# Performance work log

Measured on AMD Instinct MI355X. Metric: run time of the kernel, lower is better.

Reference implementation:

```python
"""Hybrid YOCO-style decoder trunk: DEPTH//2 chunked causal gMLP (spatial-gating) layers, then DEPTH-DEPTH//2 multi-head latent attention layers that all read one shared K/V.

Shared K/V: the compressed latent, the rotary key, and the per-head keys and values are computed once from the residual stream after the last gMLP layer.
Conditioning: every sub-layer (and the shared K/V path) is modulated by an adaLN shift/scale, and each residual add uses an adaLN gate from c.

Inputs:  x (BATCH, SEQ, D_MODEL) float32, c (BATCH, D_MODEL) float32, plus the weights.
Output:  (BATCH, SEQ, D_MODEL).
"""
import jax, jax.numpy as jnp
from jax import lax

D_MODEL = 2048
BATCH = 4
SEQ = 8192
DEPTH = 4

N_A_LAYERS = DEPTH // 2
N_B_LAYERS = DEPTH - N_A_LAYERS
GM_WIDTH = 2 * D_MODEL
GM_GROUPS = 16
GM_GROUP_DIM = GM_WIDTH // GM_GROUPS
CHUNK = 128
N_HEADS = 16
QK_NOPE_DIM = 128
QK_ROPE_DIM = 64
V_HEAD_DIM = 128
Q_LORA_RANK = 512
KV_LORA_RANK = 512
ATTN_WIDTH = N_HEADS * V_HEAD_DIM
ROPE_THETA = 10000.0
Q_BLOCK = 128
EPS = 1e-6


def rms_norm(x, g):
    xf = x.astype(jnp.float32)
    y = xf * lax.rsqrt(jnp.mean(xf * xf, axis=-1, keepdims=True) + EPS)
    return (y * g.astype(jnp.float32)).astype(x.dtype)


def layer_norm(x, g, b):
    xf = x.astype(jnp.float32)
    mu = jnp.mean(xf, axis=-1, keepdims=True)
    xc = xf - mu
    y = xc * lax.rsqrt(jnp.mean(xc * xc, axis=-1, keepdims=True) + EPS)
    return (y * g.astype(jnp.float32) + b.astype(jnp.float32)).astype(x.dtype)


def ada_mod(c, w, b):
    return (jax.nn.silu(c) @ w + b)[:, None, :]


def rope_tables(seq_len):
    pos = jnp.arange(seq_len, dtype=jnp.float32)
    inv_freq = ROPE_THETA ** (-jnp.arange(0, QK_ROPE_DIM, 2, dtype=jnp.float32) / QK_ROPE_DIM)
    ang = pos[:, None] * inv_freq[None, :]
    return jnp.cos(ang), jnp.sin(ang)


def apply_rope(x, cos, sin):
    xf = x.astype(jnp.float32)
    x1, x2 = jnp.split(xf, 2, axis=-1)
    return jnp.concatenate([x1 * cos - x2 * sin, x2 * cos + x1 * sin], axis=-1).astype(x.dtype)


def gmlp_mixer(h, w_in, ln_g, ln_b, w_s, b_s, w_out):
    B, S, _ = h.shape
    u, v, z = jnp.split(h @ w_in, 3, axis=-1)
    u = jax.nn.gelu(u)
    v = layer_norm(jax.nn.gelu(v), ln_g, ln_b)
    causal = jnp.tril(jnp.ones((CHUNK, CHUNK), dtype=bool))
    ws = jnp.where(causal, w_s, 0.0).astype(v.dtype)
    vc = v.reshape(B, S // CHUNK, CHUNK, GM_GROUPS, GM_GROUP_DIM)
    mixed = jnp.einsum('gts,bnsgc->bntgc', ws, vc) + b_s.T[None, None, :, :, None].astype(v.dtype)
    y = u * mixed.reshape(B, S, GM_WIDTH) * jax.nn.silu(z)
    return y @ w_out


def mla_shared_kv(h, w_dkv, g_kva, w_ukv, g_kn, g_kr, cos, sin):
    B, S, _ = h.shape
    c_kv, k_r = jnp.split(h @ w_dkv, [KV_LORA_RANK], axis=-1)
    c_kv = rms_norm(c_kv, g_kva)
    kv = (c_kv @ w_ukv).reshape(B, S, N_HEADS, QK_NOPE_DIM + V_HEAD_DIM)
    k_nope, v = jnp.split(kv, [QK_NOPE_DIM], axis=-1)
    k_nope = rms_norm(k_nope, g_kn)
    k_rope = apply_rope(rms_norm(k_r, g_kr), cos, sin)
    return k_nope, k_rope, v


def causal_block_attention(q_nope, q_rope, k_nope, k_rope, v):
    B, S, H, _ = q_nope.shape
    nb = S // Q_BLOCK
    scale = (QK_NOPE_DIM + QK_ROPE_DIM) ** -0.5
    qn = q_nope.reshape(B, nb, Q_BLOCK, H, QK_NOPE_DIM).transpose(1, 0, 2, 3, 4)
    qr = q_rope.reshape(B, nb, Q_BLOCK, H, QK_ROPE_DIM).transpose(1, 0, 2, 3, 4)
    k_pos = jnp.arange(S)

    def block(args):
        qn_b, qr_b, i = args
        s = (jnp.einsum('bqhd,bkhd->bhqk', qn_b, k_nope)
             + jnp.einsum('bqhr,bkr->bhqk', qr_b, k_rope)).astype(jnp.float32) * scale
        q_pos = i * Q_BLOCK + jnp.arange(Q_BLOCK)
        s = jnp.where(k_pos[None, :] <= q_pos[:, None], s, -jnp.inf)
        p = jax.nn.softmax(s, axis=-1).astype(v.dtype)
        return jnp.einsum('bhqk,bkhd->bqhd', p, v)

    o = lax.map(block, (qn, qr, jnp.arange(nb)))
    return o.transpose(1, 0, 2, 3, 4).reshape(B, S, H, V_HEAD_DIM)


def mla_mixer(h, k_nope, k_rope, v, w_in, g_qa, w_uq, g_qn, g_qr, w_out, cos, sin):
    B, S, _ = h.shape
    c_q, z = jnp.split(h @ w_in, [Q_LORA_RANK], axis=-1)
    q = (rms_norm(c_q, g_qa) @ w_uq).reshape(B, S, N_HEADS, QK_NOPE_DIM + QK_ROPE_DIM)
    q_nope, q_rope = jnp.split(q, [QK_NOPE_DIM], axis=-1)
    q_nope = rms_norm(q_nope, g_qn)
    q_rope = apply_rope(rms_norm(q_rope, g_qr), cos[:, None, :], sin[:, None, :])
    o = causal_block_attention(q_nope, q_rope, k_nope, k_rope, v)
    y = o.reshape(B, S, ATTN_WIDTH) * jax.nn.silu(z)
    return y @ w_out


def setup_inputs(seed: int = 0) -> dict:
    key = jax.random.key(seed)
    ks = iter(jax.random.split(key, 32))
    D = D_MODEL

    def nrm(shape, std):
        return std * jax.random.normal(next(ks), shape, jnp.float32)

    return {
        "x": nrm((BATCH, SEQ, D), 1.0),
        "c": nrm((BATCH, D), 1.0),
        "ada_w": nrm((DEPTH, D, 3 * D), 0.5 * D ** -0.5),
        "ada_b": nrm((DEPTH, 3 * D), 0.02),
        "norm_g": 1.0 + nrm((DEPTH, D), 0.02),
        "a_w_in": nrm((N_A_LAYERS, D, 3 * GM_WIDTH), D ** -0.5),
        "a_ln_g": 1.0 + nrm((N_A_LAYERS, GM_WIDTH), 0.02),
        "a_ln_b": nrm((N_A_LAYERS, GM_WIDTH), 0.02),
        "a_w_s": nrm((N_A_LAYERS, GM_GROUPS, CHUNK, CHUNK), CHUNK ** -0.5),
        "a_b_s": 1.0 + nrm((N_A_LAYERS, GM_GROUPS, CHUNK), 0.1),
        "a_w_out": nrm((N_A_LAYERS, GM_WIDTH, D), GM_WIDTH ** -0.5),
        "kv_ada_w": nrm((D, 2 * D), 0.5 * D ** -0.5),
        "kv_ada_b": nrm((2 * D,), 0.02),
        "kv_norm_g": 1.0 + nrm((D,), 0.02),
        "kv_w_dkv": nrm((D, KV_LORA_RANK + QK_ROPE_DIM), D ** -0.5),
        "kv_g_kva": 1.0 + nrm((KV_LORA_RANK,), 0.02),
        "kv_w_ukv": nrm((KV_LORA_RANK, N_HEADS * (QK_NOPE_DIM + V_HEAD_DIM)), KV_LORA_RANK ** -0.5),
        "kv_g_kn": 1.0 + nrm((QK_NOPE_DIM,), 0.02),
        "kv_g_kr": 1.0 + nrm((QK_ROPE_DIM,), 0.02),
        "b_w_in": nrm((N_B_LAYERS, D, Q_LORA_RANK + ATTN_WIDTH), D ** -0.5),
        "b_g_qa": 1.0 + nrm((N_B_LAYERS, Q_LORA_RANK), 0.02),
        "b_w_uq": nrm((N_B_LAYERS, Q_LORA_RANK, N_HEADS * (QK_NOPE_DIM + QK_ROPE_DIM)), Q_LORA_RANK ** -0.5),
        "b_g_qn": 1.0 + nrm((N_B_LAYERS, QK_NOPE_DIM), 0.02),
        "b_g_qr": 1.0 + nrm((N_B_LAYERS, QK_ROPE_DIM), 0.02),
        "b_w_out": nrm((N_B_LAYERS, ATTN_WIDTH, D), ATTN_WIDTH ** -0.5),
    }


def reference(x, c, ada_w, ada_b, norm_g, a_w_in, a_ln_g, a_ln_b, a_w_s, a_b_s, a_w_out,
              kv_ada_w, kv_ada_b, kv_norm_g, kv_w_dkv, kv_g_kva, kv_w_ukv, kv_g_kn, kv_g_kr,
              b_w_in, b_g_qa, b_w_uq, b_g_qn, b_g_qr, b_w_out):
    cos, sin = rope_tables(x.shape[1])
    k_nope = k_rope = v = None
    for i in range(DEPTH):
        if i == N_A_LAYERS:
            kv_shift, kv_scale = jnp.split(ada_mod(c, kv_ada_w, kv_ada_b), 2, axis=-1)
            h_kv = rms_norm(x, kv_norm_g) * (1.0 + kv_scale) + kv_shift
            k_nope, k_rope, v = mla_shared_kv(h_kv, kv_w_dkv, kv_g_kva, kv_w_ukv, kv_g_kn, kv_g_kr, cos, sin)
        shift, scale, gate = jnp.split(ada_mod(c, ada_w[i], ada_b[i]), 3, axis=-1)
        h = rms_norm(x, norm_g[i]) * (1.0 + scale) + shift
        if i < N_A_LAYERS:
            out = gmlp_mixer(h, a_w_in[i], a_ln_g[i], a_ln_b[i], a_w_s[i], a_b_s[i], a_w_out[i])
        else:
            j = i - N_A_LAYERS
            out = mla_mixer(h, k_nope, k_rope, v, b_w_in[j], b_g_qa[j], b_w_uq[j], b_g_qn[j],
                            b_g_qr[j], b_w_out[j], cos, sin)
        x = x + gate * out
    return x
```

## Files before the change

kernel.hip:

```cpp
#include <hip/hip_runtime.h>
#include <hip/hip_cooperative_groups.h>
#include <cstdio>
#include <cstdint>
namespace cg = cooperative_groups;

#ifndef PHSEL
#define PHSEL 0xFFFF
#endif
#ifndef REP_ATTN
#define REP_ATTN 1
#endif
#ifndef REP_MIX
#define REP_MIX 1
#endif
#ifndef REP_AIN
#define REP_AIN 1
#endif
#ifndef REP_GEMM
#define REP_GEMM 1
#endif
#ifndef REP_LIGHT
#define REP_LIGHT 1
#endif
#ifndef MK_SINGLE
// ... 83 lines not shown
        __builtin_amdgcn_fence(__ATOMIC_RELEASE, "agent");
        const unsigned old = __hip_atomic_fetch_add(bar + 64 * (1 + g), 1u, __ATOMIC_RELAXED, __HIP_MEMORY_SCOPE_AGENT);
        if (old + 1u == cnt * epoch) {
            __builtin_amdgcn_fence(__ATOMIC_ACQ_REL, "agent");
            __hip_atomic_fetch_add(bar, 1u, __ATOMIC_RELAXED, __HIP_MEMORY_SCOPE_AGENT);
        }
        while (__hip_atomic_load(bar, __ATOMIC_RELAXED, __HIP_MEMORY_SCOPE_AGENT) < ngrp * epoch) __builtin_amdgcn_s_sleep(1);
        __builtin_amdgcn_fence(__ATOMIC_ACQUIRE, "agent");
    }
    __syncthreads();
}

namespace pg8 {
constexpr int BM = 256, BK = 64, HALF = 128, HTB = HALF * BK * 2, STAGE_BYTES = 8 * HTB, NXCD = 8, WGM = 8;
__host__ __device__ __forceinline__ int lds_byte(int r, int c) { const int st = (r >> 4) * 2 + (c >> 5), rr = r & 15, cc = c & 31, ob = rr * 64 + cc * 2; return st * 1024 + (ob ^ (((ob >> 9) & 1) << 5)); }
__host__ __device__ __forceinline__ void stage_rc(int b, int& R, int& C) { const int st = b / 1024, sb = b % 1024, swz = sb ^ (((sb >> 9) & 1) << 5); R = (st >> 1) * 16 + swz / 64; C = (st & 1) * 32 + (swz % 64) / 2; }
__host__ __device__ __forceinline__ int perm32(int rho) { const int n = rho >> 4, i = rho & 15; return 8 * (i >> 2) + 4 * n + (i & 3); }
struct Unit { int pm, pn; };
struct Gemm { const bf16_t* A; const bf16_t* Bt; int M, N, K; int a_rs; size_t a_kstep; };
struct StaticOrder {
    int nM, nN, nwg, G, c, wgm;
    __host__ __device__ void init(int M, int N, int G_, int c_, int wgm_) { nM = M / BM; nN = N / BM; nwg = nM * nN; G = G_; c = c_; wgm = wgm_; }
    __host__ __device__ bool next(int i, Unit& u) const {
        const long L = (long)i * G + c; if (L >= nwg) return false;
        int wgid = (int)L; { const int q = nwg / NXCD, r = nwg % NXCD, xcd = wgid % NXCD, off = wgid / NXCD; wgid = (xcd < r ? xcd * (q + 1) : r * (q + 1) + (xcd - r) * q) + off; }
        const int nig = wgm * nN, gid = wgid / nig, fm = gid * wgm, gsz = (nM - fm) < wgm ? (nM - fm) : wgm;
        u.pm = fm + ((wgid % nig) % gsz); u.pn = (wgid % nig) / gsz; return true;
    }
    __device__ __forceinline__ void a_ready(const Unit&) const {}
    __device__ __forceinline__ void done(const Unit&) const {}
};

template <class Epi, class Sched>
__device__ __forceinline__ void gemm_phase(const int TID, LAS unsigned char* lds, const Gemm g, const Sched& S, const Epi& E) {
    const int tid = TID, wid = __builtin_amdgcn_readfirstlane(tid >> 6), lane = tid & 63, wr = wid >> 2, wc = wid & 3, fr = lane & 15, fq = lane >> 4;
    const int K = g.K, nt = K / BK;
    unsigned voffA[2], voffB[2];
#pragma unroll
    for (int i = 0; i < 2; ++i) { int R, C; stage_rc(tid * 16 + i * 8192, R, C); const int Rb = Epi::PERM ? ((R & ~31) + perm32(R & 31)) : R;
        voffA[i] = (unsigned)(R * g.a_rs + C) * 2u; voffB[i] = (unsigned)(Rb * K + C) * 2u; }
    const size_t kstep = (size_t)(BK * 2), kstepA = g.a_kstep;
    const size_t hstep = (size_t)HALF * K * 2, hstepA = (size_t)HALF * g.a_rs * 2;
    const size_t tstep = 2 * hstep, tstepA = 2 * hstepA;
    const unsigned ldsw = (unsigned)wid * 1024u;
    const int aoff = lds_byte(wr * 64 + fr, fq * 8), boff = lds_byte(wc * 32 + fr, fq * 8);
#define PG8_SA(b, h) (((b) * 2 + (h)) * HTB)
#define PG8_SB(b, h) ((4 + (b) * 2 + (h)) * HTB)
// ... 234 lines not shown
                        float r[8];
#pragma unroll
                        for (int n = 0; n < 2; ++n)
#pragma unroll
                            for (int i = 0; i < 4; ++i) r[4 * n + i] = silu_f(acc[ai][bj][m][n][i]);
                        *(u32x4*)(Z + row * 2048 + col) = pack8f(r);
                    }
                }
        }
    }
};
struct EpiScaled {
    static constexpr bool PERM = true;
    bf16_t* O; int ldc; const float* ssq;
    __device__ __forceinline__ void operator()(const f32x4 (&acc)[2][2][4][2], const Unit& u, int wr, int wc, int fr_, int fq_) const {
        int fr = fr_, fq = fq_; asm volatile("" : "+v"(fr), "+v"(fq));
        const int row0 = u.pm * 256 + wr * 64 + fr;
#pragma unroll
        for (int ai = 0; ai < 2; ++ai)
#pragma unroll
            for (int m = 0; m < 4; ++m) {
                const size_t row = (size_t)(row0 + ai * 128 + m * 16);
                const f32x4 a = *(const f32x4*)(ssq + row * 8), b = *(const f32x4*)(ssq + row * 8 + 4);
                const float rs = rsqrtf((a[0] + a[1] + a[2] + a[3] + b[0] + b[1] + b[2] + b[3]) * (1.0f / 512.0f) + EPS);
#pragma unroll
                for (int bj = 0; bj < 2; ++bj) {
                    const int col = u.pn * 256 + bj * 128 + wc * 32 + 8 * fq;
                    float r[8];
#pragma unroll
                    for (int n = 0; n < 2; ++n)
#pragma unroll
                        for (int i = 0; i < 4; ++i) r[4 * n + i] = acc[ai][bj][m][n][i] * rs;
                    *(u32x4*)(O + row * ldc + col) = pack8f(r);
                }
            }
    }
};
struct EpiVT {
    static constexpr bool PERM = false;
    bf16_t* VT; const float* ssq;
    __device__ __forceinline__ void operator()(const f32x4 (&acc)[2][2][4][2], const Unit& u, int wr, int wc, int fr_, int fq_) const {
        int fr = fr_, fq = fq_; asm volatile("" : "+v"(fr), "+v"(fq));
        const int row0 = u.pm * 256 + wr * 64 + fr;
        const int pg = ((fq & 1) << 1) | (fq >> 1);
#pragma unroll
        for (int bj = 0; bj < 2; ++bj)
#pragma unroll
            for (int n = 0; n < 2; ++n) {
                const int tb = u.pn * 256 + bj * 128 + wc * 32 + 16 * n;
                const int tok0 = tb + 4 * fq;
                f32x4 rs;
#pragma unroll
                for (int i = 0; i < 4; ++i) {
                    const f32x4 a = *(const f32x4*)(ssq + (size_t)(tok0 + i) * 8), b = *(const f32x4*)(ssq + (size_t)(tok0 + i) * 8 + 4);
                    rs[i] = rsqrtf((a[0] + a[1] + a[2] + a[3] + b[0] + b[1] + b[2] + b[3]) * (1.0f / 512.0f) + EPS);
                }
                const int pos0 = tb + 4 * pg;
#pragma unroll
                for (int ai = 0; ai < 2; ++ai)
#pragma unroll
                    for (int m = 0; m < 4; ++m) {
                        const size_t row = (size_t)(row0 + ai * 128 + m * 16);
                        const f32x4 v = acc[ai][bj][m][n] * rs;
                        u32x2 o = {cvt_pk_bf16(v[0], v[1]), cvt_pk_bf16(v[2], v[3])};
                        *(u32x2*)(VT + row * T + pos0) = o;
                    }
            }
    }
};

template <class Epi> __device__ __forceinline__ void run_gemm(const int TID, const int BID, LAS unsigned char* lds, const bf16_t* A, const bf16_t* Bt, int M, int N, int K, const Epi& E, const bool a_blocked = false) {
    pg8::Gemm g{A, Bt, M, N, K, a_blocked ? 64 : K, a_blocked ? (size_t)M * 128 : (size_t)128}; pg8::StaticOrder S; S.init(M, N, (int)gridDim.x, (int)BID, 4);
    pg8::gemm_phase<Epi, pg8::StaticOrder>(TID, lds, g, S, E);
}

struct Params {
    const float* in[25];
    float* out;
    unsigned char* ws;
    int ph_lo, ph_hi;
};
enum { I_X = 0, I_C, I_ADA_W, I_ADA_B, I_NORM_G, I_A_W_IN, I_A_LN_G, I_A_LN_B, I_A_W_S, I_A_B_S, I_A_W_OUT, I_KV_ADA_W, I_KV_ADA_B, I_KV_NORM_G, I_KV_W_DKV, I_KV_G_KVA,
       I_KV_W_UKV, I_KV_G_KN, I_KV_G_KR, I_B_W_IN, I_B_G_QA, I_B_W_UQ, I_B_G_QN, I_B_G_QR, I_B_W_OUT };

__device__ __forceinline__ void conv_tile(const int TID, unsigned char* shm, const float* src, int ldsrc, int srccol0, int K, int k0, bf16_t* dst, int n0, const float* scale) {
    float* tile = (float*)shm;
    const int tid = TID;
    {
        const int kk = tid >> 4, c4 = tid & 15;
        f32x4 v[8];
#pragma unroll
        for (int i = 0; i < 8; ++i) {
            v[i] = (f32x4){0.f, 0.f, 0.f, 0.f};
            if (srccol0 >= 0) v[i] = *(const f32x4*)(src + (size_t)(k0 + kk + 32 * i) * ldsrc + srccol0 + 4 * c4);
        }
#pragma unroll
// ... 107 lines not shown
            } else if (j < 11) {
                const int l = j - 9; K = 512; ldsrc = 3072; src = p.in[I_B_W_UQ] + (size_t)l * 512 * 3072; dst = (bf16_t*)(ws + WS_WUQ) + (size_t)l * 3072 * 512; scale = p.in[I_B_G_QA] + l * 512;
                const int nt_ = rem / 2; k0 = (rem % 2) * 256; n0 = nt_ * 64; srccol0 = n0;
            } else {
                const int l = j - 11; K = 2048; ldsrc = 2048; src = p.in[I_B_W_OUT] + (size_t)l * 2048 * 2048; dst = (bf16_t*)(ws + WS_WOUTB) + (size_t)l * 2048 * 2048;
                const int nt_ = rem / 8; k0 = (rem % 8) * 256; n0 = nt_ * 64; srccol0 = n0;
            }
            conv_tile(TID, shm, src, ldsrc, srccol0, K, k0, dst, n0, scale);
        }
    }
}

__device__ __forceinline__ void phase_norm(const int TID, const int BID, const float* x, const float* g1, const float* sh1, const float* sc1, int ld1, bf16_t* h1,
                           const float* g2, const float* sh2, const float* sc2, int ld2, bf16_t* h2) {
    const int lane = TID & 63, wid = TID >> 6;
    for (int row = BID * 8 + wid; row < T; row += gridDim.x * 8) {
        const int b = row >> 13;
        const f32x4* xr = (const f32x4*)(x + (size_t)row * DM);
        f32x4 v[8]; float ss = 0.f;
#pragma unroll
        for (int i = 0; i < 8; ++i) { v[i] = xr[lane + 64 * i]; ss += v[i][0] * v[i][0] + v[i][1] * v[i][1] + v[i][2] * v[i][2] + v[i][3] * v[i][3]; }
#pragma unroll
        for (int o = 32; o >= 1; o >>= 1) ss += __shfl_xor(ss, o);
        const float rs = rsqrtf(ss * (1.0f / 2048.0f) + EPS);
#pragma unroll
        for (int i = 0; i < 8; ++i) {
            const int k = 4 * (lane + 64 * i);
            const f32x4 gg = *(const f32x4*)(g1 + k), sc = *(const f32x4*)(sc1 + (size_t)b * ld1 + k), sh = *(const f32x4*)(sh1 + (size_t)b * ld1 + k);
            const f32x4 o = (v[i] * rs) * gg * (sc + 1.0f) + sh;
            u32x2 w = {cvt_pk_bf16(o[0], o[1]), cvt_pk_bf16(o[2], o[3])};
            *(u32x2*)(h1 + (size_t)row * DM + k) = w;
        }
        if (h2) {
#pragma unroll
            for (int i = 0; i < 8; ++i) {
                const int k = 4 * (lane + 64 * i);
                const f32x4 gg = *(const f32x4*)(g2 + k), sc = *(const f32x4*)(sc2 + (size_t)b * ld2 + k), sh = *(const f32x4*)(sh2 + (size_t)b * ld2 + k);
                const f32x4 o = (v[i] * rs) * gg * (sc + 1.0f) + sh;
                u32x2 w = {cvt_pk_bf16(o[0], o[1]), cvt_pk_bf16(o[2], o[3])};
                *(u32x2*)(h2 + (size_t)row * DM + k) = w;
            }
        }
    }
}

__device__ __forceinline__ void phase_mix(const int TID, const int BID, unsigned char* shm, bf16_t* P, const bf16_t* GVT, const float* stats, const bf16_t* ws16, const float* b_s, const float* ln_g, const float* ln_b, const bool ident) {
    constexpr int LD = 136;
// ... 86 lines not shown
            __syncthreads();
        }
    }
}

__device__ __forceinline__ void phase_kpost(const int TID, const int BID, bf16_t* KN, const float* KRAW, bf16_t* KROPE, const float* g_kn, const float* g_kr, const float* cosT, const float* sinT, const bool ident) {
    const int lane = TID & 63, wid = TID >> 6;
    const int gw = BID * 8 + wid, nw = gridDim.x * 8;
    {
        const int sub = lane >> 4, l16 = lane & 15;
        const f32x4 ga = *(const f32x4*)(g_kn + l16 * 8), gb = *(const f32x4*)(g_kn + l16 * 8 + 4);
        const size_t nrows = (size_t)T * 16;
        for (size_t r0 = (size_t)gw * 4 + sub; r0 < nrows; r0 += (size_t)nw * 16) {
            u32x4 raw[4];
#pragma unroll
            for (int u = 0; u < 4; ++u) { const size_t r = r0 + (size_t)u * nw * 4; if (r < nrows) raw[u] = *(const u32x4*)(KN + r * 128 + l16 * 8); }
#pragma unroll
            for (int u = 0; u < 4; ++u) {
                const size_t r = r0 + (size_t)u * nw * 4;
                float v[8]; float ss = 0.f;
#pragma unroll
                for (int q = 0; q < 4; ++q) { v[2 * q] = bflo(raw[u][q]); v[2 * q + 1] = bfhi(raw[u][q]); ss += v[2 * q] * v[2 * q] + v[2 * q + 1] * v[2 * q + 1]; }
                ss += __shfl_xor(ss, 1); ss += __shfl_xor(ss, 2); ss += __shfl_xor(ss, 4); ss += __shfl_xor(ss, 8);
                const float rs = rsqrtf(ss * (1.0f / 128.0f) + EPS);
#pragma unroll
                for (int e = 0; e < 8; ++e) v[e] = v[e] * rs * (e < 4 ? ga[e & 3] : gb[e & 3]);
                if (r < nrows) *(u32x4*)(KN + r * 128 + l16 * 8) = ident ? raw[u] : pack8f(v);
            }
        }
    }
    {
        const float gk = g_kr[lane];
        for (int t0 = gw; t0 < T; t0 += nw * 4) {
            float xs[4];
#pragma unroll
            for (int u = 0; u < 4; ++u) { const int t = t0 + u * nw; xs[u] = t < T ? KRAW[(size_t)t * 64 + lane] : 0.f; }
#pragma unroll
            for (int u = 0; u < 4; ++u) {
                const int t = t0 + u * nw;
                const float x = xs[u];
                float ss = x * x;
#pragma unroll
                for (int o = 32; o >= 1; o >>= 1) ss += __shfl_xor(ss, o);
                const float y = x * rsqrtf(ss * (1.0f / 64.0f) + EPS) * gk;
                const float other = __shfl_xor(y, 32);
                const int pos = t & (SEQ - 1), i = lane & 31;
                if (t < T) {
                    const float c = cosT[pos * 32 + i], s = sinT[pos * 32 + i];
                    const float o = lane < 32 ? (y * c - other * s) : (y * c + other * s);
                    KROPE[(size_t)t * 64 + lane] = (bf16_t)(cvt_pk_bf16(o, 0.f) & 0xffffu);
                }
            }
        }
    }
}

__device__ __forceinline__ void phase_attn(const int TID, const int BID, unsigned char* shm, const bf16_t* Q, const bf16_t* KN, const bf16_t* KR, const bf16_t* VT, const bf16_t* Zs, bf16_t* Y,
                                           const float* g_qn, const float* g_qr, const float* cosT, const float* sinT) {
    constexpr int KROWB = 400, VROWB = 144, KBYTES = 64 * KROWB, BUFB = KBYTES + 128 * VROWB;
    const int tid = TID, wid = __builtin_amdgcn_readfirstlane(tid >> 6), lane = tid & 63, lq = lane & 31, hi = lane >> 5;
    const int kn_r = tid >> 4, kn_c = tid & 15;
    const int kr_r = tid >> 3, kr_c = tid & 7;
    const int v_r = tid >> 3, v_c = tid & 7;
    const unsigned koff = kn_r * 2048 + kn_c * 8, roff = kr_r * 64 + kr_c * 8, voff = (unsigned)v_r * T + v_c * 8;
    const int kfrag = lq * KROWB + hi * 16;
    const int vfrag = KBYTES + lq * VROWB + hi * 16;
    for (int item = BID; item < 1024; item += gridDim.x) {
        const int bh = item >> 4, pr = item & 15, b = bh >> 4, h = bh & 15;
        const int tokb = b * SEQ;
        for (int half = 0; half < 2; ++half) {
            const int qb = half == 0 ? (31 - pr) : pr;
            const int q0 = qb * 256, nt = 4 * (qb + 1);
            int lqo = lq, hio = hi; asm volatile("" : "+v"(lqo), "+v"(hio));
            const int qrow = q0 + wid * 32 + lq;
            const int qrow_o = q0 + wid * 32 + lqo;
            bf16x8 qf[12];
            {
                const bf16_t* qp = Q + (size_t)(tokb + qrow_o) * 3072 + h * 192 + hio * 8;
#pragma unroll
                for (int ks = 0; ks < 12; ++ks) qf[ks] = *(const bf16x8*)(qp + ks * 16);
                float ssn = 0.f, ssr = 0.f;
#pragma unroll
                for (int ks = 0; ks < 12; ++ks)
#pragma unroll
                    for (int j = 0; j < 8; ++j) { const float v = bf2f((unsigned short)qf[ks][j]); if (ks < 8) ssn += v * v; else ssr += v * v; }
                ssn = x32_sum(ssn); ssr = x32_sum(ssr);
                const float rn = rsqrtf(ssn * (1.0f / 128.0f) + EPS) * QSCALE;
                const float rr = rsqrtf(ssr * (1.0f / 64.0f) + EPS);
#pragma unroll
                for (int ks = 0; ks < 8; ++ks) {
                    const f32x4 ga = *(const f32x4*)(g_qn + ks * 16 + hio * 8), gb = *(const f32x4*)(g_qn + ks * 16 + hio * 8 + 4);
                    float r[8];
#pragma unroll
                    for (int j = 0; j < 8; ++j) r[j] = bf2f((unsigned short)qf[ks][j]) * rn * (j < 4 ? ga[j & 3] : gb[j & 3]);
                    const u32x4 o = pack8f(r);
                    qf[ks] = *(const bf16x8*)&o;
                }
#pragma unroll
                for (int kk = 0; kk < 2; ++kk) {
                    const int i0 = 16 * kk + 8 * hio;
                    float r1[8], r2[8];
#pragma unroll
                    for (int j = 0; j < 8; ++j) {
                        const float x1 = bf2f((unsigned short)qf[8 + kk][j]) * rr * g_qr[i0 + j];
                        const float x2 = bf2f((unsigned short)qf[10 + kk][j]) * rr * g_qr[32 + i0 + j];
                        const float c = cosT[qrow_o * 32 + i0 + j], s = sinT[qrow_o * 32 + i0 + j];
                        r1[j] = (x1 * c - x2 * s) * QSCALE; r2[j] = (x2 * c + x1 * s) * QSCALE;
                    }
                    const u32x4 o1 = pack8f(r1), o2 = pack8f(r2);
                    qf[8 + kk] = *(const bf16x8*)&o1; qf[10 + kk] = *(const bf16x8*)&o2;
                }
// ... 6 lines not shown
            float m_run = 0.f, l_run = 0.f; bool mz = true;
            u32x4 st0, st1, st2, st3, st4;
#define ATT_ISSUE_K(t_) do { const size_t tok0 = (size_t)tokb + (size_t)(t_) * 64; \
                const bf16_t* knb = uniform_ptr(KN + tok0 * 2048 + h * 128); const bf16_t* krb = uniform_ptr(KR + tok0 * 64); \
                st0 = *(const u32x4*)(knb + koff); \
                st1 = *(const u32x4*)(knb + koff + 32 * 2048); \
                st2 = *(const u32x4*)(krb + roff); } while (0)
#define ATT_ISSUE_V(t_) do { const size_t tok0 = (size_t)tokb + (size_t)(t_) * 64; \
                const bf16_t* vtb = uniform_ptr(VT + (size_t)(h * 128) * T + tok0); \
                st3 = *(const u32x4*)(vtb + voff); \
                st4 = *(const u32x4*)(vtb + voff + 64 * T); } while (0)
#define ATT_WRITE(buf_) do { unsigned char* bp = shm + (buf_) * BUFB; \
                *(u32x4*)(bp + kn_r * KROWB + kn_c * 16) = st0; \
                *(u32x4*)(bp + (kn_r + 32) * KROWB + kn_c * 16) = st1; \
                *(u32x4*)(bp + kr_r * KROWB + 256 + kr_c * 16) = st2; \
                *(u32x4*)(bp + KBYTES + v_r * VROWB + v_c * 16) = st3; \
                *(u32x4*)(bp + KBYTES + (v_r + 64) * VROWB + v_c * 16) = st4; } while (0)
            __syncthreads();
            ATT_ISSUE_K(0); ATT_ISSUE_V(0);
            ATT_WRITE(0);
            __syncthreads();
            for (int t = 0; t < nt; ++t) {
                const bool has_next = (t + 1 < nt);
                if (has_next) ATT_ISSUE_K(t + 1);
                const int rel = t - (nt - 4);
                const bool active = rel <= (wid >> 1);
                const unsigned char* bp = shm + (t & 1) * BUFB;
                bf16x8 pf[4];
                if (active) {
                    f32x16 S0, S1;
#pragma unroll
                    for (int r = 0; r < 16; ++r) { S0[r] = 0.f; S1[r] = 0.f; }
#define SB_() __builtin_amdgcn_sched_barrier(0)
#define LDK_(dst, ks) do { dst[0] = *(const bf16x8*)(bp + kfrag + (ks) * 32); dst[1] = *(const bf16x8*)(bp + kfrag + 12800 + (ks) * 32); \
                        dst[2] = *(const bf16x8*)(bp + kfrag + ((ks) + 1) * 32); dst[3] = *(const bf16x8*)(bp + kfrag + 12800 + ((ks) + 1) * 32); } while (0)
#define MMK_(s_, ks) do { S0 = __builtin_amdgcn_mfma_f32_32x32x16_bf16(s_[0], qf[ks], S0, 0, 0, 0); S1 = __builtin_amdgcn_mfma_f32_32x32x16_bf16(s_[1], qf[ks], S1, 0, 0, 0); \
                        S0 = __builtin_amdgcn_mfma_f32_32x32x16_bf16(s_[2], qf[(ks) + 1], S0, 0, 0, 0); S1 = __builtin_amdgcn_mfma_f32_32x32x16_bf16(s_[3], qf[(ks) + 1], S1, 0, 0, 0); } while (0)
                    {
                        bf16x8 fa[4], fb[4];
                        LDK_(fa, 0); SB_();
                        LDK_(fb, 2); MMK_(fa, 0); SB_();
                        LDK_(fa, 4); MMK_(fb, 2); SB_();
                        LDK_(fb, 6); MMK_(fa, 4); SB_();
                        LDK_(fa, 8); MMK_(fb, 6); SB_();
                        LDK_(fb, 10); MMK_(fa, 8); SB_();
                        MMK_(fb, 10); SB_();
                    }
                    if (rel >= 0) {
                        const int dq = qrow - t * 64 - 4 * hi;
#pragma unroll
                        for (int r = 0; r < 16; ++r) {
                            const int c = (r & 3) + 8 * (r >> 2);
                            if (c > dq) S0[r] = -__builtin_inff();
                            if (c + 32 > dq) S1[r] = -__builtin_inff();
                        }
                    }
                    float mx = fmaxf(S0[0], S1[0]);
#pragma unroll
                    for (int r = 1; r < 16; ++r) mx = fmaxf(mx, fmaxf(S0[r], S1[r]));
                    mx = x32_max(mx);
                    const bool viol = (mx > 12.0f) || (t == 0 && mx < -64.0f);
                    const bool fast = mz && (__builtin_amdgcn_ballot_w64(viol) == 0ull);
                    if (!fast) {
                        mz = false;
                        const float mn = (t == 0) ? mx : fmaxf(m_run, mx);
                        const float alpha = (t == 0) ? 1.0f : __builtin_amdgcn_exp2f(m_run - mn);
                        m_run = mn;
                        l_run *= alpha;
#pragma unroll
                        for (int r = 0; r < 16; ++r) { S0[r] -= mn; S1[r] -= mn; }
#pragma unroll
                        for (int d = 0; d < 4; ++d)
#pragma unroll
                            for (int r = 0; r < 16; ++r) O[d][r] *= alpha;
                    }
                    float ps = 0.f, ps2 = 0.f;
#pragma unroll
                    for (int r = 0; r < 16; ++r) { S0[r] = __builtin_amdgcn_exp2f(S0[r]); S1[r] = __builtin_amdgcn_exp2f(S1[r]); ps += S0[r]; ps2 += S1[r]; }
                    l_run += ps + ps2;
                    {
                        u32x4 a = {cvt_pk_bf16(S0[0], S0[1]), cvt_pk_bf16(S0[2], S0[3]), cvt_pk_bf16(S0[4], S0[5]), cvt_pk_bf16(S0[6], S0[7])};
                        u32x4 bq = {cvt_pk_bf16(S0[8], S0[9]), cvt_pk_bf16(S0[10], S0[11]), cvt_pk_bf16(S0[12], S0[13]), cvt_pk_bf16(S0[14], S0[15])};
                        u32x4 c = {cvt_pk_bf16(S1[0], S1[1]), cvt_pk_bf16(S1[2], S1[3]), cvt_pk_bf16(S1[4], S1[5]), cvt_pk_bf16(S1[6], S1[7])};
                        u32x4 d = {cvt_pk_bf16(S1[8], S1[9]), cvt_pk_bf16(S1[10], S1[11]), cvt_pk_bf16(S1[12], S1[13]), cvt_pk_bf16(S1[14], S1[15])};
                        pf[0] = *(const bf16x8*)&a; pf[1] = *(const bf16x8*)&bq; pf[2] = *(const bf16x8*)&c; pf[3] = *(const bf16x8*)&d;
                    }
                }
                if (has_next) ATT_ISSUE_V(t + 1);
                if (active) {
#define LDV_(dst, dp, kp) do { dst[0] = *(const bf16x8*)(bp + vfrag + (2 * (dp)) * 4608 + (2 * (kp)) * 32); dst[1] = *(const bf16x8*)(bp + vfrag + (2 * (dp) + 1) * 4608 + (2 * (kp)) * 32); \
                        dst[2] = *(const bf16x8*)(bp + vfrag + (2 * (dp)) * 4608 + (2 * (kp) + 1) * 32); dst[3] = *(const bf16x8*)(bp + vfrag + (2 * (dp) + 1) * 4608 + (2 * (kp) + 1) * 32); } while (0)
#define MMV_(s_, dp, kp) do { O[2 * (dp)] = __builtin_amdgcn_mfma_f32_32x32x16_bf16(s_[0], pf[2 * (kp)], O[2 * (dp)], 0, 0, 0); O[2 * (dp) + 1] = __builtin_amdgcn_mfma_f32_32x32x16_bf16(s_[1], pf[2 * (kp)], O[2 * (dp) + 1], 0, 0, 0); \
                        O[2 * (dp)] = __builtin_amdgcn_mfma_f32_32x32x16_bf16(s_[2], pf[2 * (kp) + 1], O[2 * (dp)], 0, 0, 0); O[2 * (dp) + 1] = __builtin_amdgcn_mfma_f32_32x32x16_bf16(s_[3], pf[2 * (kp) + 1], O[2 * (dp) + 1], 0, 0, 0); } while (0)
                    {
                        bf16x8 fa[4], fb[4];
                        SB_();
                        LDV_(fa, 0, 0); SB_();
                        LDV_(fb, 0, 1); MMV_(fa, 0, 0); SB_();
                        LDV_(fa, 1, 0); MMV_(fb, 0, 1); SB_();
                        LDV_(fb, 1, 1); MMV_(fa, 1, 0); SB_();
                        MMV_(fb, 1, 1); SB_();
                    }
                }
                if (has_next) ATT_WRITE((t + 1) & 1);
                __syncthreads();
            }
#undef SB_
#undef LDK_
#undef MMK_
#undef LDV_
#undef MMV_
#undef ATT_ISSUE_K
#undef ATT_ISSUE_V
#undef ATT_WRITE
            const float lt = x32_sum(l_run);
            const float inv = 1.0f / lt;
            int lqe = lq, hie = hi; asm volatile("" : "+v"(lqe), "+v"(hie));
            const size_t yoff = (size_t)(tokb + q0 + wid * 32 + lqe) * 2048 + h * 128 + 4 * hie;
            const bf16_t* zp = Zs + yoff; bf16_t* yp = Y + yoff;
#pragma unroll
            for (int db = 0; db < 4; ++db)
#pragma unroll
                for (int g4 = 0; g4 < 4; ++g4) {
                    bf16_t* pp = yp + db * 32 + g4 * 8;
                    const u32x2 zv = *(const u32x2*)(zp + db * 32 + g4 * 8);
                    u32x2 o = {cvt_pk_bf16(O[db][4 * g4 + 0] * inv * bflo(zv[0]), O[db][4 * g4 + 1] * inv * bfhi(zv[0])),
                               cvt_pk_bf16(O[db][4 * g4 + 2] * inv * bflo(zv[1]), O[db][4 * g4 + 3] * inv * bfhi(zv[1]))};
                    *(u32x2*)pp = o;
                }
        }
    }
}

enum { PH_PREP = 0, PH_NORM_A0, PH_AIN0, PH_MIX0, PH_AOUT0, PH_NORM_A1, PH_AIN1, PH_MIX1, PH_AOUT1, PH_NORM_KV, PH_DKV_BIN0, PH_UKV_UQ0, PH_KPOST, PH_ATTN0, PH_BOUT0,
// ... 3 lines not shown
#else
#define RG_(x) x,
#endif
#if REP_AIN == 2
#define RI_(x) x, x,
#else
#define RI_(x) x,
#endif
#if REP_MIX == 2
#define RM_(x) x, (x) | 0x80,
#else
#define RM_(x) x,
#endif
#if REP_ATTN == 2
#define RA_(x) x, x,
#else
#define RA_(x) x,
#endif
#if REP_LIGHT == 2
#define RL_(x) x, x,
#else
#define RL_(x) x,
#endif
__device__ const unsigned char g_seq[] = { RL_(PH_PREP) RL_(PH_NORM_A0) RI_(PH_AIN0) RM_(PH_MIX0) RG_(PH_AOUT0) RL_(PH_NORM_A1) RI_(PH_AIN1) RM_(PH_MIX1) PH_AOUT1, RL_(PH_NORM_KV) RG_(PH_DKV_BIN0) RG_(PH_UKV_UQ0)
                                           RM_(PH_KPOST) RA_(PH_ATTN0) PH_BOUT0, RL_(PH_NORM_B1) RG_(PH_BIN1) RG_(PH_UQ1) RA_(PH_ATTN1) PH_BOUT1 };
constexpr int NSEQ = (int)sizeof(g_seq);

__global__ void __launch_bounds__(512, 2) mega(Params p) {
    extern __shared__ __attribute__((aligned(16))) unsigned char shm[];
    LAS unsigned char* lds = (LAS unsigned char*)shm;
    for (int pi = p.ph_lo; pi < p.ph_hi; ++pi) {
        const int phv = g_seq[pi]; const int ph = phv & 0x7f; const bool ident = (phv & 0x80) != 0;
        int TID = threadIdx.x, BID = blockIdx.x; unsigned char* ws = p.ws;
        asm volatile("" : "+v"(TID), "+s"(BID));
        const float* mod = (const float*)(ws + WS_MOD);
        const float* kvmod = (const float*)(ws + WS_KVMOD);
        const float* cosT = (const float*)(ws + WS_COS);
        const float* sinT = (const float*)(ws + WS_SIN);
        switch (ph) {
#if PHSEL & 1
        case PH_PREP: phase_prep(TID, BID, p, ws, shm); break;
#endif
#if PHSEL & 2
        case PH_NORM_A0: case PH_NORM_A1: case PH_NORM_B1: {
            const int l = ph == PH_NORM_A0 ? 0 : (ph == PH_NORM_A1 ? 1 : 3);
            const float* x = l == 0 ? p.in[I_X] : p.out;
            const float* m = mod + (size_t)l * 4 * 6144;
            phase_norm(TID, BID, x, p.in[I_NORM_G] + l * DM, m, m + 2048, 6144, (bf16_t*)(ws + WA_H), nullptr, nullptr, nullptr, 0, nullptr);
        } break;
#endif
#if PHSEL & 4
        case PH_NORM_KV: {
            const float* m = mod + (size_t)2 * 4 * 6144;
            phase_norm(TID, BID, p.out, p.in[I_NORM_G] + 2 * DM, m, m + 2048, 6144, (bf16_t*)(ws + WB_H), p.in[I_KV_NORM_G], kvmod, kvmod + 2048, 4096, (bf16_t*)(ws + WB_HKV));
        } break;
#endif
// ... 102 lines not shown
```

Before: 10.47 ms.

## Split attention softmax into two key halves and interleave exp with MFMA

The attention inner loop now computes the two 32-key score halves separately. It runs the max/exp of the first half while the second half's QK MFMAs and the first PV loads are in flight, rescaling the already-packed P when the running max changes. The next K/V tile loads are issued together after the QK stage instead of being split around it. Several small register-pressure and scalarization tweaks (int loop index, opaque TID/ws, EPS folding in rsqrt, int phase table) accompany it, at the risk of extra rescale work and bf16 re-rounding of P on the slow path.

Result: no change. 10.35 ms (-1.1%).

```diff
diff --git a/kernel.hip b/kernel.hip
--- a/kernel.hip
+++ b/kernel.hip
@@ -129,7 +129,7 @@
     int nM, nN, nwg, G, c, wgm;
     __host__ __device__ void init(int M, int N, int G_, int c_, int wgm_) { nM = M / BM; nN = N / BM; nwg = nM * nN; G = G_; c = c_; wgm = wgm_; }
     __host__ __device__ bool next(int i, Unit& u) const {
-        const long L = (long)i * G + c; if (L >= nwg) return false;
+        const int L = i * G + c; if (L >= nwg) return false;
         int wgid = (int)L; { const int q = nwg / NXCD, r = nwg % NXCD, xcd = wgid % NXCD, off = wgid / NXCD; wgid = (xcd < r ? xcd * (q + 1) : r * (q + 1) + (xcd - r) * q) + off; }
         const int nig = wgm * nN, gid = wgid / nig, fm = gid * wgm, gsz = (nM - fm) < wgm ? (nM - fm) : wgm;
         u.pm = fm + ((wgid % nig) % gsz); u.pn = (wgid % nig) / gsz; return true;
@@ -410,7 +410,7 @@
             for (int m = 0; m < 4; ++m) {
                 const size_t row = (size_t)(row0 + ai * 128 + m * 16);
                 const f32x4 a = *(const f32x4*)(ssq + row * 8), b = *(const f32x4*)(ssq + row * 8 + 4);
-                const float rs = rsqrtf((a[0] + a[1] + a[2] + a[3] + b[0] + b[1] + b[2] + b[3]) * (1.0f / 512.0f) + EPS);
+                const float rs = rsqrtf(((a[0] + a[1] + a[2] + a[3] + b[0] + b[1] + b[2] + b[3]) + EPS * 512.0f) * (1.0f / 512.0f));
 #pragma unroll
                 for (int bj = 0; bj < 2; ++bj) {
                     const int col = u.pn * 256 + bj * 128 + wc * 32 + 8 * fq;
@@ -441,7 +441,7 @@
 #pragma unroll
                 for (int i = 0; i < 4; ++i) {
                     const f32x4 a = *(const f32x4*)(ssq + (size_t)(tok0 + i) * 8), b = *(const f32x4*)(ssq + (size_t)(tok0 + i) * 8 + 4);
-                    rs[i] = rsqrtf((a[0] + a[1] + a[2] + a[3] + b[0] + b[1] + b[2] + b[3]) * (1.0f / 512.0f) + EPS);
+                    rs[i] = rsqrtf(((a[0] + a[1] + a[2] + a[3] + b[0] + b[1] + b[2] + b[3]) + EPS * 512.0f) * (1.0f / 512.0f));
                 }
                 const int pos0 = tb + 4 * pg;
 #pragma unroll
@@ -459,7 +459,8 @@
 
 template <class Epi> __device__ __forceinline__ void run_gemm(const int TID, const int BID, LAS unsigned char* lds, const bf16_t* A, const bf16_t* Bt, int M, int N, int K, const Epi& E, const bool a_blocked = false) {
     pg8::Gemm g{A, Bt, M, N, K, a_blocked ? 64 : K, a_blocked ? (size_t)M * 128 : (size_t)128}; pg8::StaticOrder S; S.init(M, N, (int)gridDim.x, (int)BID, 4);
-    pg8::gemm_phase<Epi, pg8::StaticOrder>(TID, lds, g, S, E);
+    int tid_ = TID; asm volatile("" : "+v"(tid_));
+    pg8::gemm_phase<Epi, pg8::StaticOrder>(tid_, lds, g, S, E);
 }
 
 struct Params {
@@ -613,7 +614,7 @@
         for (int i = 0; i < 8; ++i) { v[i] = xr[lane + 64 * i]; ss += v[i][0] * v[i][0] + v[i][1] * v[i][1] + v[i][2] * v[i][2] + v[i][3] * v[i][3]; }
 #pragma unroll
         for (int o = 32; o >= 1; o >>= 1) ss += __shfl_xor(ss, o);
-        const float rs = rsqrtf(ss * (1.0f / 2048.0f) + EPS);
+        const float rs = rsqrtf((ss + EPS * 2048.0f) * (1.0f / 2048.0f));
 #pragma unroll
         for (int i = 0; i < 8; ++i) {
             const int k = 4 * (lane + 64 * i);
@@ -746,7 +747,7 @@
 #pragma unroll
                 for (int q = 0; q < 4; ++q) { v[2 * q] = bflo(raw[u][q]); v[2 * q + 1] = bfhi(raw[u][q]); ss += v[2 * q] * v[2 * q] + v[2 * q + 1] * v[2 * q + 1]; }
                 ss += __shfl_xor(ss, 1); ss += __shfl_xor(ss, 2); ss += __shfl_xor(ss, 4); ss += __shfl_xor(ss, 8);
-                const float rs = rsqrtf(ss * (1.0f / 128.0f) + EPS);
+                const float rs = rsqrtf((ss + EPS * 128.0f) * (1.0f / 128.0f));
 #pragma unroll
                 for (int e = 0; e < 8; ++e) v[e] = v[e] * rs * (e < 4 ? ga[e & 3] : gb[e & 3]);
                 if (r < nrows) *(u32x4*)(KN + r * 128 + l16 * 8) = ident ? raw[u] : pack8f(v);
@@ -766,7 +767,7 @@
                 float ss = x * x;
 #pragma unroll
                 for (int o = 32; o >= 1; o >>= 1) ss += __shfl_xor(ss, o);
-                const float y = x * rsqrtf(ss * (1.0f / 64.0f) + EPS) * gk;
+                const float y = x * rsqrtf((ss + EPS * 64.0f) * (1.0f / 64.0f)) * gk;
                 const float other = __shfl_xor(y, 32);
                 const int pos = t & (SEQ - 1), i = lane & 31;
                 if (t < T) {
@@ -809,8 +810,8 @@
 #pragma unroll
                     for (int j = 0; j < 8; ++j) { const float v = bf2f((unsigned short)qf[ks][j]); if (ks < 8) ssn += v * v; else ssr += v * v; }
                 ssn = x32_sum(ssn); ssr = x32_sum(ssr);
-                const float rn = rsqrtf(ssn * (1.0f / 128.0f) + EPS) * QSCALE;
-                const float rr = rsqrtf(ssr * (1.0f / 64.0f) + EPS);
+                const float rn = rsqrtf((ssn + EPS * 128.0f) * (1.0f / 128.0f)) * QSCALE;
+                const float rr = rsqrtf((ssr + EPS * 64.0f) * (1.0f / 64.0f));
 #pragma unroll
                 for (int ks = 0; ks < 8; ++ks) {
                     const f32x4 ga = *(const f32x4*)(g_qn + ks * 16 + hio * 8), gb = *(const f32x4*)(g_qn + ks * 16 + hio * 8 + 4);
@@ -863,94 +864,79 @@
             __syncthreads();
             for (int t = 0; t < nt; ++t) {
                 const bool has_next = (t + 1 < nt);
-                if (has_next) ATT_ISSUE_K(t + 1);
                 const int rel = t - (nt - 4);
                 const bool active = rel <= (wid >> 1);
                 const unsigned char* bp = shm + (t & 1) * BUFB;
                 bf16x8 pf[4];
+#define SB_() __builtin_amdgcn_sched_barrier(0)
+#define LDKH_(dst, h_, ks0_) do { _Pragma("unroll") for (int j_ = 0; j_ < 4; ++j_) dst[j_] = *(const bf16x8*)(bp + kfrag + (h_) * 12800 + ((ks0_) + j_) * 32); } while (0)
+#define MMH_(S_, src, ks0_) do { _Pragma("unroll") for (int j_ = 0; j_ < 4; ++j_) S_ = __builtin_amdgcn_mfma_f32_32x32x16_bf16(src[j_], qf[(ks0_) + j_], S_, 0, 0, 0); } while (0)
+#define LDVK_(dst, kk_) do { _Pragma("unroll") for (int j_ = 0; j_ < 4; ++j_) dst[j_] = *(const bf16x8*)(bp + vfrag + j_ * 4608 + (kk_) * 32); } while (0)
+#define MMVK_(src, kk_) do { _Pragma("unroll") for (int j_ = 0; j_ < 4; ++j_) O[j_] = __builtin_amdgcn_mfma_f32_32x32x16_bf16(src[j_], pf[kk_], O[j_], 0, 0, 0); } while (0)
+#define EXPR_(S_, r0_, r1_) do { _Pragma("unroll") for (int r_ = (r0_); r_ < (r1_); ++r_) { S_[r_] = __builtin_amdgcn_exp2f(S_[r_]); ps += S_[r_]; } } while (0)
+#define PACK_(S_, k0_) do { u32x4 a_ = {cvt_pk_bf16(S_[0], S_[1]), cvt_pk_bf16(S_[2], S_[3]), cvt_pk_bf16(S_[4], S_[5]), cvt_pk_bf16(S_[6], S_[7])}; \
+                        u32x4 b_ = {cvt_pk_bf16(S_[8], S_[9]), cvt_pk_bf16(S_[10], S_[11]), cvt_pk_bf16(S_[12], S_[13]), cvt_pk_bf16(S_[14], S_[15])}; \
+                        pf[k0_] = *(const bf16x8*)&a_; pf[(k0_) + 1] = *(const bf16x8*)&b_; } while (0)
+#define HALFPRE_(S_, koff_, EXTRA_) do { \
+                        if (rel >= 0) { const int dq = qrow - t * 64 - 4 * hi - (koff_); float ninf_; asm volatile("v_mov_b32 %0, 0xff800000" : "=v"(ninf_)); \
+                            _Pragma("unroll") for (int r_ = 0; r_ < 16; ++r_) { const int c_ = (r_ & 3) + 8 * (r_ >> 2); if (c_ > dq) S_[r_] = ninf_; } } \
+                        float mx = S_[0]; \
+                        _Pragma("unroll") for (int r_ = 1; r_ < 16; ++r_) mx = fmaxf(mx, S_[r_]); \
+                        mx = x32_max(mx); \
+                        const bool first_ = (t == 0) && ((koff_) == 0); \
+                        const bool viol = (mx > 12.0f) || (first_ && mx < -64.0f); \
+                        const bool fast = mz && (__builtin_amdgcn_ballot_w64(viol) == 0ull); \
+                        if (!fast) { \
+                            mz = false; \
+                            const float mn = first_ ? mx : fmaxf(m_run, mx); \
+                            const float alpha = first_ ? 1.0f : __builtin_amdgcn_exp2f(m_run - mn); \
+                            m_run = mn; l_run *= alpha; EXTRA_ \
+                            _Pragma("unroll") for (int r_ = 0; r_ < 16; ++r_) S_[r_] -= mn; \
+                            _Pragma("unroll") for (int d_ = 0; d_ < 4; ++d_) _Pragma("unroll") for (int r_ = 0; r_ < 16; ++r_) O[d_][r_] *= alpha; \
+                        } } while (0)
+                f32x16 S1;
+                float ps = 0.f;
+                bf16x8 fc[4];
                 if (active) {
-                    f32x16 S0, S1;
+                    f32x16 S0;
 #pragma unroll
                     for (int r = 0; r < 16; ++r) { S0[r] = 0.f; S1[r] = 0.f; }
-#define SB_() __builtin_amdgcn_sched_barrier(0)
-#define LDK_(dst, ks) do { dst[0] = *(const bf16x8*)(bp + kfrag + (ks) * 32); dst[1] = *(const bf16x8*)(bp + kfrag + 12800 + (ks) * 32); \
-                        dst[2] = *(const bf16x8*)(bp + kfrag + ((ks) + 1) * 32); dst[3] = *(const bf16x8*)(bp + kfrag + 12800 + ((ks) + 1) * 32); } while (0)
-#define MMK_(s_, ks) do { S0 = __builtin_amdgcn_mfma_f32_32x32x16_bf16(s_[0], qf[ks], S0, 0, 0, 0); S1 = __builtin_amdgcn_mfma_f32_32x32x16_bf16(s_[1], qf[ks], S1, 0, 0, 0); \
-                        S0 = __builtin_amdgcn_mfma_f32_32x32x16_bf16(s_[2], qf[(ks) + 1], S0, 0, 0, 0); S1 = __builtin_amdgcn_mfma_f32_32x32x16_bf16(s_[3], qf[(ks) + 1], S1, 0, 0, 0); } while (0)
-                    {
-                        bf16x8 fa[4], fb[4];
-                        LDK_(fa, 0); SB_();
-                        LDK_(fb, 2); MMK_(fa, 0); SB_();
-                        LDK_(fa, 4); MMK_(fb, 2); SB_();
-                        LDK_(fb, 6); MMK_(fa, 4); SB_();
-                        LDK_(fa, 8); MMK_(fb, 6); SB_();
-                        LDK_(fb, 10); MMK_(fa, 8); SB_();
-                        MMK_(fb, 10); SB_();
-                    }
-                    if (rel >= 0) {
-                        const int dq = qrow - t * 64 - 4 * hi;
-#pragma unroll
-                        for (int r = 0; r < 16; ++r) {
-                            const int c = (r & 3) + 8 * (r >> 2);
-                            if (c > dq) S0[r] = -__builtin_inff();
-                            if (c + 32 > dq) S1[r] = -__builtin_inff();
-                        }
-                    }
-                    float mx = fmaxf(S0[0], S1[0]);
-#pragma unroll
-                    for (int r = 1; r < 16; ++r) mx = fmaxf(mx, fmaxf(S0[r], S1[r]));
-                    mx = x32_max(mx);
-                    const bool viol = (mx > 12.0f) || (t == 0 && mx < -64.0f);
-                    const bool fast = mz && (__builtin_amdgcn_ballot_w64(viol) == 0ull);
-                    if (!fast) {
-                        mz = false;
-                        const float mn = (t == 0) ? mx : fmaxf(m_run, mx);
-                        const float alpha = (t == 0) ? 1.0f : __builtin_amdgcn_exp2f(m_run - mn);
-                        m_run = mn;
-                        l_run *= alpha;
-#pragma unroll
-                        for (int r = 0; r < 16; ++r) { S0[r] -= mn; S1[r] -= mn; }
-#pragma unroll
-                        for (int d = 0; d < 4; ++d)
-#pragma unroll
-                            for (int r = 0; r < 16; ++r) O[d][r] *= alpha;
-                    }
-                    float ps = 0.f, ps2 = 0.f;
-#pragma unroll
-                    for (int r = 0; r < 16; ++r) { S0[r] = __builtin_amdgcn_exp2f(S0[r]); S1[r] = __builtin_amdgcn_exp2f(S1[r]); ps += S0[r]; ps2 += S1[r]; }
-                    l_run += ps + ps2;
-                    {
-                        u32x4 a = {cvt_pk_bf16(S0[0], S0[1]), cvt_pk_bf16(S0[2], S0[3]), cvt_pk_bf16(S0[4], S0[5]), cvt_pk_bf16(S0[6], S0[7])};
-                        u32x4 bq = {cvt_pk_bf16(S0[8], S0[9]), cvt_pk_bf16(S0[10], S0[11]), cvt_pk_bf16(S0[12], S0[13]), cvt_pk_bf16(S0[14], S0[15])};
-                        u32x4 c = {cvt_pk_bf16(S1[0], S1[1]), cvt_pk_bf16(S1[2], S1[3]), cvt_pk_bf16(S1[4], S1[5]), cvt_pk_bf16(S1[6], S1[7])};
-                        u32x4 d = {cvt_pk_bf16(S1[8], S1[9]), cvt_pk_bf16(S1[10], S1[11]), cvt_pk_bf16(S1[12], S1[13]), cvt_pk_bf16(S1[14], S1[15])};
-                        pf[0] = *(const bf16x8*)&a; pf[1] = *(const bf16x8*)&bq; pf[2] = *(const bf16x8*)&c; pf[3] = *(const bf16x8*)&d;
-                    }
-                }
-                if (has_next) ATT_ISSUE_V(t + 1);
+                    bf16x8 fa[4], fb[4];
+                    LDKH_(fa, 0, 0); SB_();
+                    LDKH_(fb, 0, 4); SB_(); MMH_(S0, fa, 0); SB_();
+                    LDKH_(fa, 0, 8); SB_(); MMH_(S0, fb, 4); SB_();
+                    LDKH_(fb, 1, 0); SB_(); MMH_(S0, fa, 8); SB_();
+                    HALFPRE_(S0, 0, ); SB_();
+                    LDKH_(fa, 1, 4); SB_(); MMH_(S1, fb, 0); EXPR_(S0, 0, 6); SB_();
+                    LDKH_(fb, 1, 8); SB_(); MMH_(S1, fa, 4); EXPR_(S0, 6, 11); SB_();
+                    LDVK_(fc, 0); SB_(); MMH_(S1, fb, 8); EXPR_(S0, 11, 16); SB_();
+                    PACK_(S0, 0);
+                }
+                if (has_next) { ATT_ISSUE_K(t + 1); ATT_ISSUE_V(t + 1); }
                 if (active) {
-#define LDV_(dst, dp, kp) do { dst[0] = *(const bf16x8*)(bp + vfrag + (2 * (dp)) * 4608 + (2 * (kp)) * 32); dst[1] = *(const bf16x8*)(bp + vfrag + (2 * (dp) + 1) * 4608 + (2 * (kp)) * 32); \
-                        dst[2] = *(const bf16x8*)(bp + vfrag + (2 * (dp)) * 4608 + (2 * (kp) + 1) * 32); dst[3] = *(const bf16x8*)(bp + vfrag + (2 * (dp) + 1) * 4608 + (2 * (kp) + 1) * 32); } while (0)
-#define MMV_(s_, dp, kp) do { O[2 * (dp)] = __builtin_amdgcn_mfma_f32_32x32x16_bf16(s_[0], pf[2 * (kp)], O[2 * (dp)], 0, 0, 0); O[2 * (dp) + 1] = __builtin_amdgcn_mfma_f32_32x32x16_bf16(s_[1], pf[2 * (kp)], O[2 * (dp) + 1], 0, 0, 0); \
-                        O[2 * (dp)] = __builtin_amdgcn_mfma_f32_32x32x16_bf16(s_[2], pf[2 * (kp) + 1], O[2 * (dp)], 0, 0, 0); O[2 * (dp) + 1] = __builtin_amdgcn_mfma_f32_32x32x16_bf16(s_[3], pf[2 * (kp) + 1], O[2 * (dp) + 1], 0, 0, 0); } while (0)
-                    {
-                        bf16x8 fa[4], fb[4];
-                        SB_();
-                        LDV_(fa, 0, 0); SB_();
-                        LDV_(fb, 0, 1); MMV_(fa, 0, 0); SB_();
-                        LDV_(fa, 1, 0); MMV_(fb, 0, 1); SB_();
-                        LDV_(fb, 1, 1); MMV_(fa, 1, 0); SB_();
-                        MMV_(fb, 1, 1); SB_();
-                    }
-                }
+                    bf16x8 fb[4];
+#define RESC_P0_ { ps *= alpha; _Pragma("unroll") for (int k_ = 0; k_ < 2; ++k_) { u32x4 w_ = *(const u32x4*)&pf[k_]; \
+                        _Pragma("unroll") for (int q_ = 0; q_ < 4; ++q_) w_[q_] = cvt_pk_bf16(bflo(w_[q_]) * alpha, bfhi(w_[q_]) * alpha); pf[k_] = *(const bf16x8*)&w_; } }
+                    HALFPRE_(S1, 32, RESC_P0_); SB_();
+#undef RESC_P0_
+                    LDVK_(fb, 1); SB_(); MMVK_(fc, 0); EXPR_(S1, 0, 8); SB_();
+                    LDVK_(fc, 2); SB_(); MMVK_(fb, 1); EXPR_(S1, 8, 16); SB_();
+                    PACK_(S1, 2);
+                    l_run += ps;
+                    LDVK_(fb, 3); SB_(); MMVK_(fc, 2); SB_();
+                    MMVK_(fb, 3); SB_();
+                }
+#undef SB_
+#undef LDKH_
+#undef MMH_
+#undef LDVK_
+#undef MMVK_
+#undef EXPR_
+#undef PACK_
+#undef HALFPRE_
                 if (has_next) ATT_WRITE((t + 1) & 1);
                 __syncthreads();
             }
-#undef SB_
-#undef LDK_
-#undef MMK_
-#undef LDV_
-#undef MMV_
 #undef ATT_ISSUE_K
 #undef ATT_ISSUE_V
 #undef ATT_WRITE
@@ -1000,16 +986,18 @@
 #else
 #define RL_(x) x,
 #endif
-__device__ const unsigned char g_seq[] = { RL_(PH_PREP) RL_(PH_NORM_A0) RI_(PH_AIN0) RM_(PH_MIX0) RG_(PH_AOUT0) RL_(PH_NORM_A1) RI_(PH_AIN1) RM_(PH_MIX1) PH_AOUT1, RL_(PH_NORM_KV) RG_(PH_DKV_BIN0) RG_(PH_UKV_UQ0)
+__device__ const int g_seq[] = { RL_(PH_PREP) RL_(PH_NORM_A0) RI_(PH_AIN0) RM_(PH_MIX0) RG_(PH_AOUT0) RL_(PH_NORM_A1) RI_(PH_AIN1) RM_(PH_MIX1) PH_AOUT1, RL_(PH_NORM_KV) RG_(PH_DKV_BIN0) RG_(PH_UKV_UQ0)
                                            RM_(PH_KPOST) RA_(PH_ATTN0) PH_BOUT0, RL_(PH_NORM_B1) RG_(PH_BIN1) RG_(PH_UQ1) RA_(PH_ATTN1) PH_BOUT1 };
-constexpr int NSEQ = (int)sizeof(g_seq);
+constexpr int NSEQ = (int)(sizeof(g_seq) / sizeof(int));
 
 __global__ void __launch_bounds__(512, 2) mega(Params p) {
     extern __shared__ __attribute__((aligned(16))) unsigned char shm[];
     LAS unsigned char* lds = (LAS unsigned char*)shm;
+    const int wid_s = __builtin_amdgcn_readfirstlane((int)(threadIdx.x >> 6));
     for (int pi = p.ph_lo; pi < p.ph_hi; ++pi) {
         const int phv = g_seq[pi]; const int ph = phv & 0x7f; const bool ident = (phv & 0x80) != 0;
-        int TID = threadIdx.x, BID = blockIdx.x; unsigned char* ws = p.ws;
+        int lane_; asm volatile("v_mbcnt_lo_u32_b32 %0, -1, 0\n\tv_mbcnt_hi_u32_b32 %0, -1, %0" : "=v"(lane_));
+        int TID = wid_s * 64 + lane_, BID = blockIdx.x; unsigned long long zoff_ = 0; asm volatile("" : "+s"(zoff_)); unsigned char* ws = p.ws + zoff_;
         asm volatile("" : "+v"(TID), "+s"(BID));
         const float* mod = (const float*)(ws + WS_MOD);
         const float* kvmod = (const float*)(ws + WS_KVMOD);
```
